# Kernel tuning notes

Hardware: AMD Instinct MI355X
Metric: run time of the kernel (lower is better)

## Reference

```python
import math
import jax
import jax.numpy as jnp
from jax import lax

D_MODEL = 1024
BATCH = 2
SEQ = 16384
DEPTH = 2

GRID_W = 64
CTX_LEN = 256
N_MOD = 9
D_FF = 2816
RMS_EPS = 1e-6
LN_EPS = 1e-5
F32 = jnp.float32
NEG_INF = -1e30

GLA_HEADS = 4
GLA_DK = 32
GLA_DV = 64
GLA_RANK = 16
GLA_GATE_TAU = 16.0
GLA_CHUNK = 64

NA_HEADS = 4
NA_DIM = 64
NA_ROWS = 8
NA_COLS = 16

DIFF_HEADS = 4
DIFF_DK = 32
DIFF_DV = 64
Q_BLOCK = 128
ROPE_BASE = 10000.0

CONV_CH = 256
CONV_K = 31

D_MIX = GLA_HEADS * GLA_DV + NA_HEADS * NA_DIM + DIFF_HEADS * DIFF_DV + CONV_CH
PROJ_SIZES = (GLA_HEADS * GLA_DK, GLA_HEADS * GLA_DK, GLA_HEADS * GLA_DV, GLA_HEADS * GLA_DV, GLA_RANK, GLA_RANK,
              NA_HEADS * NA_DIM, NA_HEADS * NA_DIM, NA_HEADS * NA_DIM,
              DIFF_HEADS * 2 * DIFF_DK, DIFF_HEADS * 2 * DIFF_DK, DIFF_HEADS * DIFF_DV,
              2 * CONV_CH)
D_PROJ = sum(PROJ_SIZES)


def rms_norm(x, w):
    xf = x.astype(F32)
    y = xf * lax.rsqrt(jnp.mean(xf * xf, axis=-1, keepdims=True) + RMS_EPS)
    return (y * w.astype(F32)).astype(x.dtype)


def layer_norm(x, g, b):
    xf = x.astype(F32)
    mu = jnp.mean(xf, axis=-1, keepdims=True)
    xc = xf - mu
    var = jnp.mean(xc * xc, axis=-1, keepdims=True)
    return (xc * lax.rsqrt(var + LN_EPS) * g.astype(F32) + b.astype(F32)).astype(x.dtype)


def modulate(x, shift, scale):
    return x * (1.0 + scale) + shift


def swiglu(h, w13, w2):
    a, u = jnp.split(h @ w13, 2, axis=-1)
    return (jax.nn.silu(a) * u) @ w2


def split_projection(z):
    offsets, acc = [], 0
    for s in PROJ_SIZES[:-1]:
        acc += s
        offsets.append(acc)
    return jnp.split(z, offsets, axis=-1)


def axial_rope_tables(seq, dim):
    t = jnp.arange(seq)
    row = (t // GRID_W).astype(F32)
    col = (t % GRID_W).astype(F32)
    half = dim // 2
    inv = 1.0 / (ROPE_BASE ** (jnp.arange(0, half, 2, dtype=F32) / half))
    ang_r = row[:, None] * inv
    ang_c = col[:, None] * inv
    ang = jnp.concatenate([ang_r, ang_r, ang_c, ang_c], axis=-1)
    return jnp.cos(ang), jnp.sin(ang)


def apply_rope(x, cos, sin):
    half = x.shape[-1] // 2

    def rot(u):
        u1, u2 = jnp.split(u, 2, axis=-1)
        return jnp.concatenate([-u2, u1], axis=-1)

    rotated = jnp.concatenate([rot(x[..., :half]), rot(x[..., half:])], axis=-1)
    cos = cos[None, :, None, :].astype(x.dtype)
    sin = sin[None, :, None, :].astype(x.dtype)
    return x * cos + rotated * sin


def softmax_attention(q, k, v):
    s = jnp.einsum('bqhd,bkhd->bhqk', q, k).astype(F32) * (q.shape[-1] ** -0.5)
    p = jax.nn.softmax(s, axis=-1).astype(v.dtype)
    return jnp.einsum('bhqk,bkhd->bqhd', p, v)


def gla_chunked(q, k, v, lg, s0):
    b_, l_, h_, dk = q.shape
    dv = v.shape[-1]
    n = l_ // GLA_CHUNK
    q, k, lg = [t.reshape(b_, n, GLA_CHUNK, h_, dk) for t in (q, k, lg)]
    v = v.reshape(b_, n, GLA_CHUNK, h_, dv)
    bcum = jnp.cumsum(lg, axis=2)
    blast = bcum[:, :, -1]
    q_in = q * jnp.exp(bcum)
    k_in = k * jnp.exp(-bcum)
    causal = jnp.tril(jnp.ones((GLA_CHUNK, GLA_CHUNK), dtype=bool))
    a = jnp.where(causal, jnp.einsum('bnihd,bnjhd->bnhij', q_in, k_in), 0.0)
    o_intra = jnp.einsum('bnhij,bnjhv->bnihv', a, v)
    k_out = k * jnp.exp(blast[:, :, None] - bcum)
    u = jnp.einsum('bnjhd,bnjhv->bnhdv', k_out, v)
    decay = jnp.exp(blast)

    def step(s, inp):
        dc, uc = inp
        return dc[..., None] * s + uc, s

    s_fin, s_prev = lax.scan(step, s0, (jnp.moveaxis(decay, 1, 0), jnp.moveaxis(u, 1, 0)))
    s_prev = jnp.moveaxis(s_prev, 0, 1)
    o_inter = jnp.einsum('bnihd,bnhdv->bnihv', q_in, s_prev)
    return (o_intra + o_inter).reshape(b_, l_, h_, dv), s_fin


def gla_final_state(k, v, lg):
    bcum = jnp.cumsum(lg, axis=1)
    kk = k * jnp.exp(bcum[:, -1:] - bcum)
    return jnp.einsum('blhd,blhv->bhdv', kk, v)


def gla_output(o, g, norm_w):
    b_, l_ = o.shape[:2]
    return rms_norm(o, norm_w).reshape(b_, l_, GLA_HEADS * GLA_DV) * jax.nn.silu(g)


def gla_group(px, pc, wa_f, ba_f, wa_b, ba_b, norm_w, ctx_out):
    def prep(p):
        q, k, v, g, a_f, a_b = p
        b_, l_ = q.shape[:2]
        q = q.reshape(b_, l_, GLA_HEADS, GLA_DK) * (GLA_DK ** -0.5)
        k = k.reshape(b_, l_, GLA_HEADS, GLA_DK)
        v = v.reshape(b_, l_, GLA_HEADS, GLA_DV)
        lg_f = (jax.nn.log_sigmoid(a_f @ wa_f + ba_f) / GLA_GATE_TAU).reshape(b_, l_, GLA_HEADS, GLA_DK)
        lg_b = (jax.nn.log_sigmoid(a_b @ wa_b + ba_b) / GLA_GATE_TAU).reshape(b_, l_, GLA_HEADS, GLA_DK)
        return q, k, v, g, lg_f, lg_b

    def flip(t):
        return jnp.flip(t, axis=1)

    qx, kx, vx, gx, fx, bx = prep(px)
    qc, kc, vc, gc, fc, bc = prep(pc)
    if ctx_out:
        zero = jnp.zeros((qc.shape[0], GLA_HEADS, GLA_DK, GLA_DV), qc.dtype)
        oc_f, sc_f = gla_chunked(qc, kc, vc, fc, zero)
        oc_b, sc_b = gla_chunked(flip(qc), flip(kc), flip(vc), flip(bc), zero)
        oc = gla_output(oc_f + flip(oc_b), gc, norm_w)
    else:
        sc_f = gla_final_state(kc, vc, fc)
        sc_b = gla_final_state(flip(kc), flip(vc), flip(bc))
        oc = None
    ox_f, _ = gla_chunked(qx, kx, vx, fx, sc_f)
    ox_b, _ = gla_chunked(flip(qx), flip(kx), flip(vx), flip(bx), sc_b)
    return gla_output(ox_f + flip(ox_b), gx, norm_w), oc


def neighborhood_attention(q, k, v, kc, vc, rpb, rows):
    b_, l_, h_, d = q.shape
    wr = min(NA_ROWS, rows)
    r = jnp.arange(rows)
    row_start = jnp.clip(r - wr // 2, 0, rows - wr)
    row_idx = row_start[:, None] + jnp.arange(wr)
    qg = q.reshape(b_, rows, GRID_W, h_, d) * (d ** -0.5)
    kg = k.reshape(b_, rows, GRID_W, h_, d)[:, row_idx]
    vg = v.reshape(b_, rows, GRID_W, h_, d)[:, row_idx]
    col = jnp.arange(GRID_W)
    col_start = jnp.clip(col - NA_COLS // 2, 0, GRID_W - NA_COLS)
    in_win = (col[None, :] >= col_start[:, None]) & (col[None, :] < col_start[:, None] + NA_COLS)
    row_off = row_idx - r[:, None] + (NA_ROWS - 1)
    col_off = jnp.clip(col[None, :] - col[:, None] + (NA_COLS - 1), 0, 2 * NA_COLS - 2)
    bias = rpb[:, row_off][..., col_off]
    bias = jnp.transpose(bias, (1, 0, 3, 2, 4)).astype(F32)
    s_win = jnp.einsum('brqhd,brikhd->brhqik', qg, kg).astype(F32) + bias
    s_win = jnp.where(in_win[:, None, :], s_win, NEG_INF)
    s_ctx = jnp.einsum('brqhd,bchd->brhqc', qg, kc).astype(F32)
    nwin = wr * GRID_W
    s = jnp.concatenate([s_win.reshape(b_, rows, h_, GRID_W, nwin), s_ctx], axis=-1)
    p = jax.nn.softmax(s, axis=-1).astype(v.dtype)
    p_win = p[..., :nwin].reshape(b_, rows, h_, GRID_W, wr, GRID_W)
    out = (jnp.einsum('brhqik,brikhd->brqhd', p_win, vg)
           + jnp.einsum('brhqc,bchd->brqhd', p[..., nwin:], vc))
    return out.reshape(b_, l_, h_ * d)


def na_group(px, pc, rpb, rows, ctx_out):
    def heads(p):
        b_, l_ = p[0].shape[:2]
        return [t.reshape(b_, l_, NA_HEADS, NA_DIM) for t in p]

    q, k, v = heads(px)
    qc, kc, vc = heads(pc)
    ox = neighborhood_attention(q, k, v, kc, vc, rpb, rows)
    if not ctx_out:
        return ox, None
    oc = softmax_attention(qc, kc, vc)
    return ox, oc.reshape(oc.shape[0], oc.shape[1], NA_HEADS * NA_DIM)


def diff_softmax_pair(q1, q2, k1, k2, v, lam):
    scale = DIFF_DK ** -0.5
    s1 = jnp.einsum('bqhd,bkhd->bhqk', q1, k1).astype(F32) * scale
    s2 = jnp.einsum('bqhd,bkhd->bhqk', q2, k2).astype(F32) * scale
    p = jax.nn.softmax(s1, axis=-1) - lam * jax.nn.softmax(s2, axis=-1)
    return jnp.einsum('bhqk,bkhd->bqhd', p.astype(v.dtype), v)


def diff_output(o, norm_w, lambda_init):
    b_, l_ = o.shape[:2]
    return (rms_norm(o, norm_w) * (1.0 - lambda_init)).reshape(b_, l_, DIFF_HEADS * DIFF_DV)


def diff_group(px, pc, lq1, lk1, lq2, lk2, norm_w, lambda_init, cos, sin, ctx_out):
    def heads(p):
        q, k, v = p
        b_, l_ = q.shape[:2]
        q = q.reshape(b_, l_, DIFF_HEADS, 2, DIFF_DK)
        k = k.reshape(b_, l_, DIFF_HEADS, 2, DIFF_DK)
        return q[..., 0, :], q[..., 1, :], k[..., 0, :], k[..., 1, :], v.reshape(b_, l_, DIFF_HEADS, DIFF_DV)

    q1, q2, k1, k2, v = heads(px)
    q1, q2, k1, k2 = [apply_rope(t, cos, sin) for t in (q1, q2, k1, k2)]
    q1c, q2c, k1c, k2c, vc = heads(pc)
    lam = (jnp.exp(jnp.sum(lq1.astype(F32) * lk1.astype(F32)))
           - jnp.exp(jnp.sum(lq2.astype(F32) * lk2.astype(F32))) + lambda_init)
    k1a = jnp.concatenate([k1c, k1], axis=1)
    k2a = jnp.concatenate([k2c, k2], axis=1)
    va = jnp.concatenate([vc, v], axis=1)
    b_, l_ = q1.shape[:2]
    nb = l_ // Q_BLOCK

    def blocks(t):
        return jnp.swapaxes(t.reshape(b_, nb, Q_BLOCK, DIFF_HEADS, DIFF_DK), 0, 1)

    o = lax.map(lambda qs: diff_softmax_pair(qs[0], qs[1], k1a, k2a, va, lam), (blocks(q1), blocks(q2)))
    o = jnp.swapaxes(o, 0, 1).reshape(b_, l_, DIFF_HEADS, DIFF_DV)
    ox = diff_output(o, norm_w, lambda_init)
    if not ctx_out:
        return ox, None
    return ox, diff_output(diff_softmax_pair(q1c, q2c, k1c, k2c, vc, lam), norm_w, lambda_init)


def conformer_conv(z, dw, dw_b, ln_g, ln_b, pw, pw_b):
    a, gte = jnp.split(z, 2, axis=-1)
    u = a * jax.nn.sigmoid(gte)
    u = lax.conv_general_dilated(u, dw[:, None, :], window_strides=(1,),
                                 padding=[(CONV_K // 2, CONV_K // 2)],
                                 dimension_numbers=('NWC', 'WIO', 'NWC'),
                                 feature_group_count=CONV_CH) + dw_b
# ... rest of the reference not shown
```

## Files before the change

kernel.hip:

```cpp
#include <hip/hip_runtime.h>
#include <hip/hip_cooperative_groups.h>
#include <cstdio>
#include <cstdint>
namespace cg = cooperative_groups;
#define MK_PER_PHASE 0
namespace pg8 {
#define PG8_LAS __attribute__((address_space(3)))
typedef unsigned short bf16_t;
typedef short bf16x8 __attribute__((ext_vector_type(8)));
typedef float f32x4 __attribute__((ext_vector_type(4)));
typedef unsigned u32x4 __attribute__((ext_vector_type(4)));
constexpr int BM = 256, BK = 64, HALF = 128, HTB = HALF * BK * 2  , STAGE_BYTES = 8 * HTB, NXCD = 8, WGM = 8;

__host__ __device__ __forceinline__ int lds_byte(int r, int c) { const int st = (r >> 4) * 2 + (c >> 5), rr = r & 15, cc = c & 31, ob = rr * 64 + cc * 2; return st * 1024 + (ob ^ (((ob >> 9) & 1) << 5)); }
__host__ __device__ __forceinline__ void stage_rc(int b, int& R, int& C) { const int st = b / 1024, sb = b % 1024, swz = sb ^ (((sb >> 9) & 1) << 5); R = (st >> 1) * 16 + swz / 64; C = (st & 1) * 32 + (swz % 64) / 2; }
__host__ __device__ __forceinline__ int perm32(int rho) { const int n = rho >> 4, i = rho & 15; return 8 * (i >> 2) + 4 * n + (i & 3); }

struct Unit { int pm, pn; };
struct Gemm { const bf16_t* A; const bf16_t* Bt; int M, N, K; };

struct StaticOrder {
    int nM, nN, nwg, G, c;
    __host__ __device__ void init(int M, int N, int G_, int c_) { nM = M / BM; nN = N / BM; nwg = nM * nN; G = G_; c = c_; }
    __host__ __device__ bool next(int i, Unit& u) const {
// ... 65 lines not shown
        for (int t = 0; t < nt; t += 2) {
            const bool last = (t == nt - 2);
            const char* a1 = cA + (size_t)(t + 1) * kstep;
            const char* a2 = last ? nA : cA + (size_t)(t + 2) * kstep; const char* b2 = last ? nB : cB + (size_t)(t + 2) * kstep;
            const char* a3 = a2 + kstep; const char* b3 = b2 + kstep;
            if (last && has_next) S.a_ready(nxt);
            if constexpr (SP2) {
            PG8_LDB(B0, 0, 0); PG8_LDB(B1, 0, 1); PG8_SCHED; PG8_LDA(At, 0, 0); PG8_STAGE(PG8_SA(1, 1), a1 + hstep, voffA);
            PG8_WAIT_V(8); PG8_WAIT_L(0); PG8_BAR; PG8_MMA(0, 0, At, B0); PG8_MMA(0, 1, At, B1); PG8_BAR; PG8_SCHED;
            PG8_LDA(At, 0, 1); PG8_STAGE(PG8_SB(0, 0), b2, voffB); PG8_STAGE(PG8_SB(0, 1), b2 + hstep, voffB); PG8_STAGE(PG8_SA(0, 0), a2, voffA);
            PG8_WAIT_V(8); PG8_WAIT_L(0); PG8_BAR; PG8_MMA(1, 0, At, B0); PG8_MMA(1, 1, At, B1); PG8_BAR; PG8_SCHED;
            PG8_LDB(B0, 1, 0); PG8_LDB(B1, 1, 1); PG8_SCHED; PG8_LDA(At, 1, 0); PG8_STAGE(PG8_SA(0, 1), a2 + hstep, voffA);
            PG8_WAIT_V(8); PG8_WAIT_L(0); PG8_BAR; PG8_MMA(0, 0, At, B0); PG8_MMA(0, 1, At, B1); PG8_BAR; PG8_SCHED;
            PG8_LDA(At, 1, 1); PG8_STAGE(PG8_SB(1, 0), b3, voffB); PG8_STAGE(PG8_SB(1, 1), b3 + hstep, voffB); PG8_STAGE(PG8_SA(1, 0), a3, voffA);
            PG8_WAIT_V(8); PG8_WAIT_L(0); PG8_BAR; PG8_MMA(1, 0, At, B0); PG8_MMA(1, 1, At, B1); PG8_BAR; PG8_SCHED;
            } else {
            PG8_LDB(B0, 0, 0); PG8_SCHED; PG8_LDA(At, 0, 0); PG8_STAGE(PG8_SA(1, 1), a1 + hstep, voffA);
            PG8_WAIT_L(8); PG8_BAR; PG8_WAIT_L(0); PG8_MMA(0, 0, At, B0); PG8_BAR; PG8_SCHED;
            PG8_LDB(B1, 0, 1); PG8_STAGE(PG8_SB(0, 0), b2, voffB);
            PG8_BAR; PG8_WAIT_L(0); PG8_MMA(0, 1, At, B1); PG8_BAR;
            PG8_LDA(At, 0, 1); PG8_STAGE(PG8_SA(0, 0), a2, voffA);
            PG8_BAR; PG8_WAIT_L(0); PG8_MMA(1, 0, At, B0); PG8_BAR; PG8_SCHED;
            PG8_STAGE(PG8_SB(0, 1), b2 + hstep, voffB);
            PG8_WAIT_V(6); PG8_BAR; PG8_MMA(1, 1, At, B1); PG8_BAR;
            PG8_LDB(B0, 1, 0); PG8_SCHED; PG8_LDA(At, 1, 0); PG8_STAGE(PG8_SA(0, 1), a2 + hstep, voffA);
            PG8_WAIT_L(8); PG8_BAR; PG8_WAIT_L(0); PG8_MMA(0, 0, At, B0); PG8_BAR; PG8_SCHED;
            PG8_LDB(B1, 1, 1); PG8_STAGE(PG8_SB(1, 0), b3, voffB);
            PG8_BAR; PG8_WAIT_L(0); PG8_MMA(0, 1, At, B1); PG8_BAR;
            PG8_LDA(At, 1, 1); PG8_STAGE(PG8_SA(1, 0), a3, voffA);
            PG8_BAR; PG8_WAIT_L(0); PG8_MMA(1, 0, At, B0); PG8_BAR; PG8_SCHED;
            PG8_STAGE(PG8_SB(1, 1), b3 + hstep, voffB);
            PG8_WAIT_V(6); PG8_BAR; PG8_MMA(1, 1, At, B1); PG8_BAR;
            }
        }
        if constexpr (ALIGN_EPI) { if (wr == 0) PG8_BAR; }
        if constexpr (!Epi::AFTER_DRAIN) { E(acc, cur, wr, wc, fr, fq); S.done(cur); }
        if (!has_next) break;
#pragma unroll
        for (int a = 0; a < 2; ++a)
#pragma unroll
            for (int b = 0; b < 2; ++b)
#pragma unroll
                for (int m = 0; m < 4; ++m)
#pragma unroll
                    for (int n = 0; n < 2; ++n) acc[a][b][m][n] = (f32x4){0.f, 0.f, 0.f, 0.f};
        cur = nxt; cA = nA; cB = nB; ++ui;
        if constexpr (ALIGN_EPI) { if (wr == 1) PG8_BAR; }
    }
    PG8_WAIT_V(0);
    if constexpr (!ALIGN_EPI) { if (wr == 0) PG8_BAR; }
    PG8_BAR;
    if constexpr (Epi::AFTER_DRAIN) { E.fused(acc, cur, wr, wc, fr, fq, lds, wid, lane); S.done(cur); }
#undef PG8_SA
#undef PG8_SB
#undef PG8_STAGE
#undef PG8_LDA
#undef PG8_LDB
#undef PG8_MMA
#undef PG8_WAIT_V
#undef PG8_WAIT_L
#undef PG8_BAR
#undef PG8_SCHED
}
}

#define LAS __attribute__((address_space(3)))
typedef unsigned short u16;
typedef unsigned char uchar;
typedef short bf16x8 __attribute__((ext_vector_type(8)));
typedef short s16x4 __attribute__((ext_vector_type(4)));
typedef float f32x4 __attribute__((ext_vector_type(4)));
typedef unsigned u32x4 __attribute__((ext_vector_type(4)));
typedef unsigned u32x2 __attribute__((ext_vector_type(2)));

constexpr int D = 1024, SEQ = 16384, CTXL = 256, DFF = 2816, DPROJ = 2848, NPROJ = 3072;
constexpr int MX = 2 * SEQ, MC = 2 * CTXL, MT = MX + MC;
constexpr int NKEY = CTXL + SEQ, NCH = NKEY / 64;
constexpr int C_GQ = 0, C_GK = 128, C_GV = 256, C_GG = 512, C_AF = 768, C_NQ = 800, C_NK = 1056, C_NV = 1312, C_DQ = 1568, C_DK = 1824, C_DV = 2080, C_CA = 2336, C_CG = 2592;
constexpr float LOG2E = 1.4426950408889634f;

constexpr size_t MiB = 1u << 20;
constexpr size_t WS_CTL = 0, WS_MOD = 1 * MiB, WS_MISC = 1 * MiB + 512 * 1024, WS_HC = 2 * MiB, WS_PWT = 4 * MiB, WS_W13 = 8 * MiB, WS_W2 = 52 * MiB, WS_WIN = 74 * MiB,
                 WS_WOUT = 86 * MiB, WS_A = 90 * MiB, WS_X = 155 * MiB, WS_VTD = 336 * MiB, WS_VTN = 353 * MiB, WS_U = 370 * MiB, WS_DEC = 403 * MiB, WS_BC = 404 * MiB, WS_END = 437 * MiB;
constexpr int LDS_BYTES = 131072;
constexpr int NPHASE = 26;

struct Args { const float* in[33]; float* out; unsigned char* ws; int ph_lo, ph_hi; };

enum { I_X = 0, I_C, I_CTX, I_CCTX, I_ADAW, I_ADAB, I_NF1, I_F1W13, I_F1W2, I_NMIX, I_WIN, I_WAF, I_BAF, I_WAB, I_BAB, I_GNORM, I_RPB, I_LQ1, I_LK1, I_LQ2, I_LK2, I_DNORM,
       I_CDW, I_CDWB, I_CLNG, I_CLNB, I_CPW, I_CPWB, I_WOUT, I_NF2, I_F2W13, I_F2W2, I_FNORM };

__device__ __forceinline__ float bf2f(unsigned short h) { return __uint_as_float(((unsigned)h) << 16); }
__device__ __forceinline__ unsigned short f2bf(float f) { unsigned u = __float_as_uint(f); return (unsigned short)((u + 0x7fffu + ((u >> 16) & 1u)) >> 16); }
__device__ __forceinline__ unsigned pk2(float lo, float hi) { return (unsigned)f2bf(lo) | ((unsigned)f2bf(hi) << 16); }
__device__ __forceinline__ float wave_sum(float v) {
#pragma unroll
    for (int o = 1; o < 64; o <<= 1) v += __shfl_xor(v, o);
    return v;
}
__device__ __forceinline__ float silu_f(float x) { return x * __builtin_amdgcn_rcpf(1.0f + __expf(-x)); }
#define WAVE_SYNC() do { asm volatile("s_waitcnt lgkmcnt(0)" ::: "memory"); __builtin_amdgcn_wave_barrier(); } while (0)
__device__ __forceinline__ int row_of(int b, int c, int tk) { return (c < 4) ? (MX + b * CTXL + c * 64 + tk) : (b * SEQ + (c - 4) * 64 + tk); }
__device__ __forceinline__ float* hrow(const Args& a, int row) { return (row < MX) ? (a.out + (size_t)row * D) : ((float*)(a.ws + WS_HC) + (size_t)(row - MX) * D); }
__device__ __forceinline__ const float* modp(const Args& a, int layer, int g, int j) { return (const float*)(a.ws + WS_MOD) + ((size_t)(layer * 3 + g) * 9 + j) * D; }

struct EpiSwiglu {
    static constexpr bool PERM = true, AFTER_DRAIN = false;
    u16* O;
    __device__ __forceinline__ void operator()(const f32x4 (&acc)[2][2][4][2], const pg8::Unit& u, int wr, int wc, int fr, int fq) const {
        const int row0 = u.pm * 256 + wr * 64 + fr, col0 = u.pn * 128 + wc * 32 + 8 * fq;
#pragma unroll
        for (int ai = 0; ai < 2; ++ai)
#pragma unroll
            for (int m = 0; m < 4; ++m) {
                u16* rowp = O + (size_t)(row0 + ai * 128 + m * 16) * DFF + col0;
                const f32x4 a0 = acc[ai][0][m][0], a1 = acc[ai][0][m][1], u0 = acc[ai][1][m][0], u1 = acc[ai][1][m][1];
                float h[8];
#pragma unroll
                for (int e = 0; e < 4; ++e) { h[e] = silu_f(a0[e]) * u0[e]; h[4 + e] = silu_f(a1[e]) * u1[e]; }
                u32x4 w; w.x = pg8::cvt_pk_bf16(h[0], h[1]); w.y = pg8::cvt_pk_bf16(h[2], h[3]); w.z = pg8::cvt_pk_bf16(h[4], h[5]); w.w = pg8::cvt_pk_bf16(h[6], h[7]);
                *(u32x4*)rowp = w;
            }
    }
};
struct EpiResid {
    static constexpr bool PERM = false, AFTER_DRAIN = false;
    float* hx; float* hc; const float* gate0;
    float coef;
    __device__ __forceinline__ void operator()(const f32x4 (&acc)[2][2][4][2], const pg8::Unit& u, int wr, int wc, int fr, int fq) const {
        const int g = u.pm < 64 ? 0 : (u.pm < 128 ? 1 : 2);
        float* base = (u.pm < 128) ? (hx + (size_t)u.pm * 256 * D) : (hc + (size_t)(u.pm - 128) * 256 * D);
        const int row0 = wr * 64 + fr, col0 = u.pn * 256 + wc * 32 + 4 * fq;
        const float* gate = gate0 + (size_t)g * 9 * D;
        f32x4 gv[2][2];
#pragma unroll
        for (int bj = 0; bj < 2; ++bj)
#pragma unroll
            for (int n = 0; n < 2; ++n) gv[bj][n] = *(const f32x4*)(gate + col0 + bj * 128 + n * 16) * coef;
#pragma unroll
        for (int ai = 0; ai < 2; ++ai)
#pragma unroll
            for (int m = 0; m < 4; ++m) {
                float* rowp = base + (size_t)(row0 + ai * 128 + m * 16) * D + col0;
#pragma unroll
                for (int bj = 0; bj < 2; ++bj)
#pragma unroll
                    for (int n = 0; n < 2; ++n) { f32x4* p = (f32x4*)(rowp + bj * 128 + n * 16); *p = *p + gv[bj][n] * acc[ai][bj][m][n]; }
            }
    }
};
struct EpiProj {
    static constexpr bool PERM = true, AFTER_DRAIN = false;
    u16* O;
    __device__ __forceinline__ void operator()(const f32x4 (&acc)[2][2][4][2], const pg8::Unit& u, int wr, int wc, int fr, int fq) const {
        const int row0 = u.pm * 256 + wr * 64 + fr, col0 = u.pn * 256 + wc * 32 + 8 * fq;
#pragma unroll
        for (int ai = 0; ai < 2; ++ai)
#pragma unroll
            for (int m = 0; m < 4; ++m) {
                u16* rowp = O + (size_t)(row0 + ai * 128 + m * 16) * DPROJ;
#pragma unroll
                for (int bj = 0; bj < 2; ++bj) {
                    const int col = col0 + bj * 128;
                    if (col < DPROJ) {
                        const f32x4 v0 = acc[ai][bj][m][0], v1 = acc[ai][bj][m][1];
                        u32x4 w; w.x = pg8::cvt_pk_bf16(v0[0], v0[1]); w.y = pg8::cvt_pk_bf16(v0[2], v0[3]); w.z = pg8::cvt_pk_bf16(v1[0], v1[1]); w.w = pg8::cvt_pk_bf16(v1[2], v1[3]);
                        *(u32x4*)(rowp + col) = w;
// ... 459 lines not shown
    int t0, L, rowbase;
    if (unit < 1024) { const int b = unit >> 9; t0 = (unit & 511) * 32; L = SEQ; rowbase = b * SEQ; }
    else { const int uu = unit - 1024, b = uu >> 3; t0 = (uu & 7) * 32; L = CTXL; rowbase = MX + b * CTXL; }
    const u16* P = (const u16*)(a.ws + WS_X);
    float* Ub = (float*)lds;
    float* Y = (float*)(lds + 65536);
    u16* Z = (u16*)(lds + 98304);
    for (int i = tid; i < 62 * 64; i += 512) {
        const int p = i >> 6, c4 = (i & 63) * 4, t = t0 - 15 + p;
        f32x4 u = (f32x4){0.f, 0.f, 0.f, 0.f};
        if (t >= 0 && t < L) {
            const u16* pr = P + (size_t)(rowbase + t) * DPROJ;
            const s16x4 av = *(const s16x4*)(pr + C_CA + c4), gv = *(const s16x4*)(pr + C_CG + c4);
#pragma unroll
            for (int e = 0; e < 4; ++e) { const float g = bf2f((u16)gv[e]); u[e] = bf2f((u16)av[e]) / (1.0f + __expf(-g)); }
        }
        *(f32x4*)(Ub + p * 256 + c4) = u;
    }
    __syncthreads();
    {
        const int c = tid & 255, th = tid >> 8;
        const float* dw = a.in[I_CDW] + (size_t)layer * 31 * 256 + c;
        float w[31];
#pragma unroll
        for (int k = 0; k < 31; ++k) w[k] = dw[k * 256];
        const float bias = a.in[I_CDWB][layer * 256 + c];
        float uw[46];
#pragma unroll
        for (int i = 0; i < 46; ++i) uw[i] = Ub[(th * 16 + i) * 256 + c];
#pragma unroll
        for (int tt = 0; tt < 16; ++tt) {
            float acc = bias;
#pragma unroll
            for (int k = 0; k < 31; ++k) acc += w[k] * uw[tt + k];
            Y[(th * 16 + tt) * 256 + c] = acc;
        }
    }
    __syncthreads();
    {
        const f32x4 g4 = *(const f32x4*)(a.in[I_CLNG] + layer * 256 + lane * 4), b4 = *(const f32x4*)(a.in[I_CLNB] + layer * 256 + lane * 4);
#pragma unroll
        for (int q = 0; q < 4; ++q) {
            const int t = wave * 4 + q;
            const f32x4 v = *(const f32x4*)(Y + t * 256 + lane * 4);
            const float mu = wave_sum((v.x + v.y) + (v.z + v.w)) * (1.0f / 256.0f);
            const f32x4 dlt = v - mu;
            const float var = wave_sum((dlt.x * dlt.x + dlt.y * dlt.y) + (dlt.z * dlt.z + dlt.w * dlt.w)) * (1.0f / 256.0f);
            const float rs = rsqrtf(var + 1e-5f);
            float z[4];
#pragma unroll
            for (int e = 0; e < 4; ++e) z[e] = silu_f(dlt[e] * rs * g4[e] + b4[e]);
            u32x2 w; w.x = pk2(z[0], z[1]); w.y = pk2(z[2], z[3]);
            *(u32x2*)(Z + t * 264 + lane * 4) = w;
        }
    }
    __syncthreads();
    {
        f32x4 acc[2][2];
#pragma unroll
        for (int i = 0; i < 2; ++i)
#pragma unroll
            for (int j = 0; j < 2; ++j) acc[i][j] = (f32x4){0.f, 0.f, 0.f, 0.f};
#pragma unroll
        for (int ks = 0; ks < 8; ++ks) {
            bf16x8 zf[2];
#pragma unroll
            for (int tb = 0; tb < 2; ++tb) zf[tb] = *(const bf16x8*)(Z + (tb * 16 + fr) * 264 + ks * 32 + fq * 8);
#pragma unroll
            for (int nbi = 0; nbi < 2; ++nbi)
#pragma unroll
                for (int tb = 0; tb < 2; ++tb) acc[nbi][tb] = __builtin_amdgcn_mfma_f32_16x16x32_bf16(wf[nbi][ks], zf[tb], acc[nbi][tb], 0, 0, 0);
        }
        u16* MIX = (u16*)(a.ws + WS_A);
#pragma unroll
        for (int nbi = 0; nbi < 2; ++nbi) {
            const int n0 = (wave * 2 + nbi) * 16 + fq * 4;
            const f32x4 pb = *(const f32x4*)(a.in[I_CPWB] + layer * 256 + n0);
#pragma unroll
            for (int tb = 0; tb < 2; ++tb) {
                const int row = rowbase + t0 + tb * 16 + fr;
                u32x2 w; w.x = pk2(acc[nbi][tb][0] + pb[0], acc[nbi][tb][1] + pb[1]); w.y = pk2(acc[nbi][tb][2] + pb[2], acc[nbi][tb][3] + pb[3]);
                *(u32x2*)(MIX + (size_t)row * D + 768 + n0) = w;
            }
        }
    }
    __syncthreads();
}

typedef float f32x2_t __attribute__((ext_vector_type(2)));
typedef __bf16 bf16x2_t __attribute__((ext_vector_type(2)));
__device__ __forceinline__ unsigned cvtpk_s(float lo, float hi) { f32x2_t v = {lo, hi}; bf16x2_t b = __builtin_convertvector(v, bf16x2_t); return __builtin_bit_cast(unsigned, b); }
__device__ __forceinline__ bf16x8 pack8(const f32x4& p0, const f32x4& p1) {
    u32x4 w; w.x = cvtpk_s(p0[0], p0[1]); w.y = cvtpk_s(p0[2], p0[3]); w.z = cvtpk_s(p1[0], p1[1]); w.w = cvtpk_s(p1[2], p1[3]);
    return __builtin_bit_cast(bf16x8, w);
}
__device__ __forceinline__ bf16x8 load_scaled8(const u16* p, float sc, float& n2) {
    const bf16x8 raw = *(const bf16x8*)p; bf16x8 o;
#pragma unroll
    for (int i = 0; i < 8; ++i) { const u16 r = f2bf(bf2f((u16)raw[i]) * sc); const float f = bf2f(r); n2 += f * f; o[i] = (short)r; }
    return o;
}

__device__ __forceinline__ void diff_unit(const Args& a, int layer, int b, int h, int q0row, int ntiles, uchar* lds) {
    int tid = threadIdx.x; asm volatile("" : "+v"(tid)); const int lane = tid & 63, wave = tid >> 6, fr = lane & 15, fq = lane >> 4;
    const u16* P = (const u16*)(a.ws + WS_X);
    const u16* VTD = (const u16*)(a.ws + WS_VTD) + (size_t)(b * 4 + h) * 64 * NKEY;
    const unsigned* ctl = (const unsigned*)(a.ws + WS_CTL) + layer * 64;
    u16* Ks = (u16*)lds;
    u16* Vs = (u16*)(lds + 2 * 64 * 64 * 2);
    const float C2 = 0.17677669529663687f * LOG2E;
    bf16x8 qf[2][2]; float negb[2][2];
#pragma unroll
    for (int qb = 0; qb < 2; ++qb)
#pragma unroll
        for (int s = 0; s < 2; ++s) {
            const int row = q0row + wave * 32 + qb * 16 + fr; float n2 = 0.f;
            qf[qb][s] = load_scaled8(P + (size_t)row * DPROJ + C_DQ + h * 64 + s * 32 + fq * 8, C2, n2);
            n2 += __shfl_xor(n2, 16); n2 += __shfl_xor(n2, 32);
            const float km = __uint_as_float(ctl[(b * 4 + h) * 2 + s]);
            negb[qb][s] = -sqrtf(n2 * km);
        }
    f32x4 O[2][2][4], Ls[2][2];
    const bf16x8 ones = (bf16x8){(short)0x3F80, (short)0x3F80, (short)0x3F80, (short)0x3F80, (short)0x3F80, (short)0x3F80, (short)0x3F80, (short)0x3F80};
#pragma unroll
    for (int qb = 0; qb < 2; ++qb)
#pragma unroll
        for (int s = 0; s < 2; ++s) { Ls[qb][s] = (f32x4){0.f, 0.f, 0.f, 0.f};
#pragma unroll
            for (int dvb = 0; dvb < 4; ++dvb) O[qb][s][dvb] = (f32x4){0.f, 0.f, 0.f, 0.f}; }
    const int sr = tid >> 3, pc = tid & 7;
    auto kaddr = [&](int t) -> const u16* { const int krow = (t < 4) ? (MX + b * CTXL + t * 64 + sr) : (b * SEQ + (t - 4) * 64 + sr); return P + (size_t)krow * DPROJ + C_DK + h * 64 + pc * 8; };
    auto vaddr = [&](int t) -> const u16* { return VTD + (size_t)sr * NKEY + t * 64 + pc * 8; };
    auto compute_tile = [&](const u16* Kb, const u16* Vb) {
        f32x4 S0[2][2], S1[2][2];
        bf16x8 pfr[2][2];
        bf16x8 vfr[4];
#define DIFF_QK(g) do { const int i_ = (g) >> 1, s_ = (g) & 1; \
            const bf16x8 kf0 = *(const bf16x8*)(Kb + ((2 * i_) * 16 + fr) * 64 + (((s_ * 4 + fq) ^ (fr >> 1)) * 8)), kf1 = *(const bf16x8*)(Kb + ((2 * i_ + 1) * 16 + fr) * 64 + (((s_ * 4 + fq) ^ (fr >> 1)) * 8)); \
            _Pragma("unroll") for (int qb = 0; qb < 2; ++qb) { const float nb = negb[qb][s_]; const f32x4 c0 = (f32x4){nb, nb, nb, nb}; \
                S0[(g) & 1][qb] = __builtin_amdgcn_mfma_f32_16x16x32_bf16(kf0, qf[qb][s_], c0, 0, 0, 0); \
                S1[(g) & 1][qb] = __builtin_amdgcn_mfma_f32_16x16x32_bf16(kf1, qf[qb][s_], c0, 0, 0, 0); } } while (0)
#define DIFF_EXP(g) do { _Pragma("unroll") for (int qb = 0; qb < 2; ++qb) { f32x4 e0, e1; \
                _Pragma("unroll") for (int j = 0; j < 4; ++j) { e0[j] = __builtin_amdgcn_exp2f(S0[(g) & 1][qb][j]); e1[j] = __builtin_amdgcn_exp2f(S1[(g) & 1][qb][j]); } \
                pfr[(g) & 1][qb] = pack8(e0, e1); } } while (0)
#define DIFF_VLOAD(i_) do { _Pragma("unroll") for (int dvb = 0; dvb < 4; ++dvb) { const u16* vp = Vb + (dvb * 16 + fr) * 72 + (2 * (i_)) * 16 + fq * 4; \
                const s16x4 lo = *(const s16x4*)vp, hi = *(const s16x4*)(vp + 16); vfr[dvb] = __builtin_shufflevector(lo, hi, 0, 1, 2, 3, 4, 5, 6, 7); } } while (0)
#define DIFF_PV(g) do { const int s_ = (g) & 1; \
            _Pragma("unroll") for (int qb = 0; qb < 2; ++qb) Ls[qb][s_] = __builtin_amdgcn_mfma_f32_16x16x32_bf16(ones, pfr[(g) & 1][qb], Ls[qb][s_], 0, 0, 0); \
            _Pragma("unroll") for (int dvb = 0; dvb < 4; ++dvb) _Pragma("unroll") for (int qb = 0; qb < 2; ++qb) \
                O[qb][s_][dvb] = __builtin_amdgcn_mfma_f32_16x16x32_bf16(vfr[dvb], pfr[(g) & 1][qb], O[qb][s_][dvb], 0, 0, 0); } while (0)
        DIFF_QK(0); DIFF_VLOAD(0);
        DIFF_QK(1); DIFF_EXP(0);
        DIFF_QK(2); DIFF_EXP(1); DIFF_PV(0);
        DIFF_QK(3); DIFF_EXP(2); DIFF_PV(1); DIFF_VLOAD(1);
        DIFF_EXP(3); DIFF_PV(2);
        DIFF_PV(3);
#undef DIFF_QK
#undef DIFF_EXP
#undef DIFF_VLOAD
#undef DIFF_PV
    };
    bf16x8 kA = *(const bf16x8*)kaddr(0), vA = *(const bf16x8*)vaddr(0), kB = *(const bf16x8*)kaddr(1), vB = *(const bf16x8*)vaddr(1);
    __syncthreads();
#pragma unroll 1
    for (int t = 0; t < ntiles; t += 2) {
        *(bf16x8*)(Ks + sr * 64 + ((pc ^ ((sr >> 1) & 7)) * 8)) = kA; *(bf16x8*)(Vs + sr * 72 + pc * 8) = vA;
// ... 163 lines not shown
    __syncthreads();
#pragma unroll 1
    for (int t = 0; t < ntiles; ++t) {
        u16* Kb = Ks + (t & 1) * 64 * 64; u16* Vb = Vs + (t & 1) * 64 * 72;
        *(bf16x8*)(Kb + sr * 64 + ((pc ^ ((sr >> 1) & 7)) * 8)) = kreg; *(bf16x8*)(Vb + sr * 72 + pc * 8) = vreg;
        __syncthreads();
        if (t + 1 < ntiles) { kreg = *(const bf16x8*)kaddr(t + 1); vreg = *(const bf16x8*)vaddr(t + 1); }
        const bool win = t < nwin; const int kr = lo + t;
        if (win && (kr < rsw || kr > rsw + 7)) continue;
        float bl[3][4];
        if (win) {
#pragma unroll
            for (int dl = 0; dl < 3; ++dl)
#pragma unroll
                for (int j = 0; j < 4; ++j) { const int co = min(max(16 * (dl - 1) + fq * 4 + j - fr + 15, 0), 30); bl[dl][j] = rpb[(kr - r + 7) * 31 + co] * LOG2E; }
        }
#pragma unroll
        for (int i = 0; i < 2; ++i) {
            bf16x8 kf[2][2], vf[4];
#pragma unroll
            for (int kbb = 0; kbb < 2; ++kbb)
#pragma unroll
                for (int ks = 0; ks < 2; ++ks) kf[kbb][ks] = *(const bf16x8*)(Kb + ((2 * i + kbb) * 16 + fr) * 64 + (((ks * 4 + fq) ^ (fr >> 1)) * 8));
#pragma unroll
            for (int dvb = 0; dvb < 4; ++dvb) { const u16* vp = Vb + (dvb * 16 + fr) * 72 + (2 * i) * 16 + fq * 4;
                const s16x4 vlo = *(const s16x4*)vp, vhi = *(const s16x4*)(vp + 16); vf[dvb] = __builtin_shufflevector(vlo, vhi, 0, 1, 2, 3, 4, 5, 6, 7); }
#pragma unroll
            for (int qq = 0; qq < 2; ++qq) {
                const int qblk = 2 * QH + qq;
                if (win && ((qblk == 0 && i == 1) || (qblk == 3 && i == 0))) continue;
                f32x4 p[2];
#pragma unroll
                for (int kbb = 0; kbb < 2; ++kbb) {
                    const int kb = 2 * i + kbb, dl = kb - qblk;
                    if (win && (dl < -1 || dl > 1)) { p[kbb] = (f32x4){0.f, 0.f, 0.f, 0.f}; continue; }
                    f32x4 acc;
#pragma unroll
                    for (int j = 0; j < 4; ++j) {
                        float iv = negb[qq];
                        if (win) { const int idx = (qq * 4 + kb) * 4 + j; const bool inw = (mlo >> idx) & 1u;
                            iv = inw ? (bl[(dl + 1) < 0 ? 0 : ((dl + 1) > 2 ? 2 : (dl + 1))][j] + negb[qq]) : -1e30f; }
                        acc[j] = iv;
                    }
#pragma unroll
                    for (int ks = 0; ks < 2; ++ks) acc = __builtin_amdgcn_mfma_f32_16x16x32_bf16(kf[kbb][ks], qf[qq][ks], acc, 0, 0, 0);
#pragma unroll
                    for (int j = 0; j < 4; ++j) acc[j] = __builtin_amdgcn_exp2f(acc[j]);
                    ls[qq] += (acc[0] + acc[1]) + (acc[2] + acc[3]);
                    p[kbb] = acc;
                }
                const bf16x8 pf = pack8(p[0], p[1]);
#pragma unroll
                for (int dvb = 0; dvb < 4; ++dvb) O[qq][dvb] = __builtin_amdgcn_mfma_f32_16x16x32_bf16(vf[dvb], pf, O[qq][dvb], 0, 0, 0);
            }
        }
    }
    u16* MIX = (u16*)(a.ws + WS_A);
#pragma unroll
    for (int qq = 0; qq < 2; ++qq) {
        const int qblk = 2 * QH + qq;
        float l = ls[qq]; l += __shfl_xor(l, 16); l += __shfl_xor(l, 32);
        const float il = 1.0f / l; const int qrow = b * SEQ + r * 64 + qblk * 16 + fr;
#pragma unroll
        for (int dvb = 0; dvb < 4; ++dvb) {
            u32x2 w; w.x = pk2(O[qq][dvb][0] * il, O[qq][dvb][1] * il); w.y = pk2(O[qq][dvb][2] * il, O[qq][dvb][3] * il);
            *(u32x2*)(MIX + (size_t)qrow * D + 256 + h * 64 + dvb * 16 + fq * 4) = w;
        }
    }
}


#ifndef PROBE_DIFF
#define PROBE_DIFF 1
#endif
#ifndef PROBE_NA
#define PROBE_NA 1
#endif
#ifndef PROBE_G13
#define PROBE_G13 1
#endif
#ifndef PROBE_G1
#define PROBE_G1 1
#endif
#ifndef PROBE_CONV
#define PROBE_CONV 1
#endif
#ifndef PROBE_G3
#define PROBE_G3 1
#endif
#ifndef PROBE_NORM
#define PROBE_NORM 1
#endif
template <int PHMASK, int PH> __device__ __forceinline__ void phase_body(const Args& a, unsigned char* lds) {
    int tid = threadIdx.x; asm volatile("" : "+v"(tid)); const int lane = tid & 63, wave = __builtin_amdgcn_readfirstlane(tid >> 6), G = gridDim.x, bid = blockIdx.x;
    u16* const Abuf = (u16*)(a.ws + WS_A);
    u16* const Xbuf = (u16*)(a.ws + WS_X);
    if constexpr (PH == 0) { if constexpr ((PHMASK & 1) != 0) phase_prep(a, lds); }
    else if constexpr (PH == NPHASE - 1) { if constexpr ((PHMASK & 2) != 0) phase_final(a); }
    else {
        constexpr int layer = (PH - 1) / 12, sp = (PH - 1) % 12;
        constexpr bool last = (layer == 1);
        constexpr int Mpost = last ? MX : MT;
        if constexpr (sp == 0) { if constexpr ((PHMASK & 2) != 0) for (int rep = 0; rep < PROBE_NORM; ++rep) phase_norm(a, layer, 0, MT, layer == 0); }
        if constexpr (sp == 3) { if constexpr ((PHMASK & 2) != 0) for (int rep = 0; rep < PROBE_NORM; ++rep) phase_norm(a, layer, 1, MT, false); }
        if constexpr (sp == 9) { if constexpr ((PHMASK & 2) != 0) for (int rep = 0; rep < PROBE_NORM; ++rep) phase_norm(a, layer, 2, Mpost, false); }
        if constexpr ((sp == 1 || sp == 10) && (PHMASK & 4)) {
            const int M = (sp == 1) ? MT : Mpost;
            pg8::Gemm g{Abuf, (const u16*)(a.ws + WS_W13) + (size_t)(layer * 2 + (sp == 1 ? 0 : 1)) * 2 * DFF * D, M, 2 * DFF, D};
            pg8::StaticOrder S; S.init(M, 2 * DFF, G, bid);
            EpiSwiglu E{Xbuf};
            for (int rep = 0; rep < PROBE_G13; ++rep) pg8::gemm_phase<EpiSwiglu, pg8::StaticOrder, true, true>((LAS unsigned char*)lds, g, S, E);
        }
        if constexpr ((sp == 2 || sp == 11) && (PHMASK & 4)) {
            const int M = (sp == 2) ? MT : Mpost;
            pg8::Gemm g{Xbuf, (const u16*)(a.ws + WS_W2) + (size_t)(layer * 2 + (sp == 2 ? 0 : 1)) * D * DFF, M, D, DFF};
            pg8::StaticOrder S; S.init(M, D, G, bid);
            EpiResid E{a.out, (float*)(a.ws + WS_HC), modp(a, layer, 0, sp == 2 ? 2 : 8), 0.5f};
            pg8::gemm_phase<EpiResid, pg8::StaticOrder, true, true>((LAS unsigned char*)lds, g, S, E);
        }
        if constexpr (sp == 4 && (PHMASK & 4)) {
            pg8::Gemm g{Abuf, (const u16*)(a.ws + WS_WIN) + (size_t)layer * NPROJ * D, MT, NPROJ, D};
            pg8::StaticOrder S; S.init(MT, NPROJ, G, bid);
            EpiProj E{Xbuf};
            pg8::gemm_phase<EpiProj, pg8::StaticOrder, true, true>((LAS unsigned char*)lds, g, S, E);
        }
        if constexpr (sp == 5) {
            if constexpr ((PHMASK & 8) != 0) for (int u = bid; u < 2 * NCH; u += G) prep_unit(a, layer, u, lds);
            __syncthreads();
            if constexpr ((PHMASK & 16) != 0) for (int rep = 0; rep < PROBE_G1; ++rep) {
                const int gw = bid * 8 + wave, NGW = G * 8;
                for (int wu = gw; wu < 4096; wu += NGW) {
                    const int dir = wu & 1, h = (wu >> 1) & 3, xc = (wu >> 3) & 255, b = wu >> 11;
                    gla_g1_wave(a, layer, b, xc + 4, h, dir, lds + wave * 16384, lane);
                }
                for (int j = 0; j < 64; ++j) if ((j * 32) % NGW == gw) {
                    const int dir = j & 1, h = (j >> 1) & 3, c = (j >> 3) & 3, b = j >> 5;
                    gla_g1_wave(a, layer, b, c, h, dir, lds + wave * 16384, lane);
                }
            }
            __syncthreads();
            const int ncu = last ? 1024 : 1040;
            if constexpr ((PHMASK & 32) != 0) {
                bf16x8 wf[2][8];
                { const u16* PWT = (const u16*)(a.ws + WS_PWT) + (size_t)layer * 256 * 256; const int fr = lane & 15, fq = lane >> 4;
#pragma unroll
                  for (int nbi = 0; nbi < 2; ++nbi)
#pragma unroll
                    for (int ks = 0; ks < 8; ++ks) wf[nbi][ks] = *(const bf16x8*)(PWT + (size_t)((wave * 2 + nbi) * 16 + fr) * 256 + ks * 32 + fq * 8); }
                for (int rep = 0; rep < PROBE_CONV; ++rep) for (int u = bid; u < ncu; u += G) conv_unit(a, layer, u, lds, wf);
            }
        }
        if constexpr (sp == 6) {
            if constexpr ((PHMASK & 64) != 0) gla_scan(a, lds);
            if constexpr ((PHMASK & 128) != 0) for (int rep = 0; rep < PROBE_NA; ++rep) for (int u = bid; u < 512; u += G) { const int uu = u >> 1; if (u & 1) na_unit<1>(a, layer, uu >> 7, (uu >> 5) & 3, uu & 31, lds); else na_unit<0>(a, layer, uu >> 7, (uu >> 5) & 3, uu & 31, lds); }
            if constexpr ((PHMASK & 128) != 0 && !last) for (int wu = bid * 8 + wave; wu < 2 * 4 * 16; wu += G * 8) na_wave(a, layer, true, wu, lane);
            if constexpr ((PHMASK & 256) != 0) for (int rep = 0; rep < PROBE_DIFF; ++rep) for (int u = bid; u < 512; u += G) { const int b = u >> 8, h = (u >> 6) & 3, qb = u & 63; diff_unit(a, layer, b, h, b * SEQ + qb * 256, NCH, lds); }
            if constexpr ((PHMASK & 256) != 0 && !last) for (int u = bid; u < 8; u += G) { const int b = u >> 2, h = u & 3; diff_unit(a, layer, b, h, MX + b * CTXL, 4, lds); }
        }
        if constexpr (sp == 7) {
            __syncthreads();
            if constexpr ((PHMASK & 512) != 0) for (int rep = 0; rep < PROBE_G3; ++rep) for (int wu = bid * 8 + wave; wu < 2 * NCH * 4; wu += G * 8) { const int c = (wu >> 2) % NCH; if (last && c < 4) continue; gla_g3_wave(a, layer, wu, lds + wave * 16384, lane); }
        }
        if constexpr (sp == 8 && (PHMASK & 4)) {
            pg8::Gemm g{Abuf, (const u16*)(a.ws + WS_WOUT) + (size_t)layer * D * D, Mpost, D, D};
            pg8::StaticOrder S; S.init(Mpost, D, G, bid);
            EpiResid E{a.out, (float*)(a.ws + WS_HC), modp(a, layer, 0, 5), 1.0f};
            pg8::gemm_phase<EpiResid, pg8::StaticOrder, true, true>((LAS unsigned char*)lds, g, S, E);
        }
    }
}
template <int PHMASK, int PH> __device__ __forceinline__ void run_phase(const Args& a, int lo, int hi, unsigned char* lds, cg::grid_group& grid) {
    if (lo <= PH && PH < hi) { if (PH > lo) grid.sync(); phase_body<PHMASK, PH>(a, lds); }
}
template <int PHMASK> __device__ __forceinline__ void run_phases(const Args& a, unsigned char* lds) {
    cg::grid_group grid = cg::this_grid();
    const int lo = a.ph_lo, hi = a.ph_hi;
#define RP(k) run_phase<PHMASK, k>(a, lo, hi, lds, grid);
    RP(0) RP(1) RP(2) RP(3) RP(4) RP(5) RP(6) RP(7) RP(8) RP(9) RP(10) RP(11) RP(12) RP(13) RP(14) RP(15) RP(16) RP(17) RP(18) RP(19) RP(20) RP(21) RP(22) RP(23) RP(24) RP(25)
#undef RP
}
extern __shared__ __attribute__((aligned(16))) unsigned char dyn_lds[];
template <int PM> __global__ void __launch_bounds__(512, 2) part_fwd(Args a) { run_phases<PM>(a, dyn_lds); }
#ifndef MK_PER_PHASE
#define MK_PER_PHASE 0
#endif
#if !MK_PER_PHASE
__global__ void __launch_bounds__(512, 2) mega_fwd(Args a) { run_phases<0xFFFF>(a, dyn_lds); }
#define MAIN_KERNEL mega_fwd
#else
#define MAIN_KERNEL part_fwd<4>
#endif
#ifndef MK_PER_PHASE
#define MK_PER_PHASE 0
#endif
extern "C" void kernel_launch(void* const* d_in, const int* in_sizes, int n_in, void* d_out, int out_size, void* d_ws, size_t ws_size, hipStream_t stream) {
    static int grid = 0;
    if (grid == 0) {
        if (n_in != 33 || ws_size < WS_END) { fprintf(stderr, "kernel_launch: unexpected n_in %d / ws_size %zu (need %zu)\n", n_in, ws_size, (size_t)WS_END); grid = -1; return; }
        int dev = 0, cus = 0, per_cu = 0;
        hipGetDevice(&dev); hipDeviceGetAttribute(&cus, hipDeviceAttributeMultiprocessorCount, dev);
        if (hipFuncSetAttribute((const void*)MAIN_KERNEL, hipFuncAttributeMaxDynamicSharedMemorySize, LDS_BYTES) != hipSuccess) { fprintf(stderr, "kernel_launch: hipFuncSetAttribute failed\n"); grid = -1; return; }
#if MK_PER_PHASE
        (void)hipFuncSetAttribute((const void*)part_fwd<1>, hipFuncAttributeMaxDynamicSharedMemorySize, LDS_BYTES); (void)hipFuncSetAttribute((const void*)part_fwd<2>, hipFuncAttributeMaxDynamicSharedMemorySize, LDS_BYTES);
        (void)hipFuncSetAttribute((const void*)part_fwd<4>, hipFuncAttributeMaxDynamicSharedMemorySize, LDS_BYTES); (void)hipFuncSetAttribute((const void*)part_fwd<56>, hipFuncAttributeMaxDynamicSharedMemorySize, LDS_BYTES);
        (void)hipFuncSetAttribute((const void*)part_fwd<448>, hipFuncAttributeMaxDynamicSharedMemorySize, LDS_BYTES); (void)hipFuncSetAttribute((const void*)part_fwd<512>, hipFuncAttributeMaxDynamicSharedMemorySize, LDS_BYTES);
#endif
        if (hipOccupancyMaxActiveBlocksPerMultiprocessor(&per_cu, (const void*)MAIN_KERNEL, 512, LDS_BYTES) != hipSuccess || per_cu < 1) { fprintf(stderr, "kernel_launch: occupancy query says %d\n", per_cu); per_cu = 1; }
        (void)hipGetLastError();
        grid = cus;
    }
    if (grid < 0) return;
    hipMemsetAsync((char*)d_ws + WS_CTL, 0, 4096, stream);
    Args a{};
    for (int i = 0; i < 33; ++i) a.in[i] = (const float*)d_in[i];
    a.out = (float*)d_out; a.ws = (unsigned char*)d_ws;
#if MK_PER_PHASE
    for (int ph = 0; ph < NPHASE; ++ph) {
        a.ph_lo = ph; a.ph_hi = ph + 1;
        const int sp = (ph == 0 || ph == NPHASE - 1) ? -1 : (ph - 1) % 12;
        if (ph == 0) hipLaunchKernelGGL(part_fwd<1>, dim3(grid), dim3(512), LDS_BYTES, stream, a);
        else if (sp == -1 || sp == 0 || sp == 3 || sp == 9) hipLaunchKernelGGL(part_fwd<2>, dim3(grid), dim3(512), LDS_BYTES, stream, a);
        else if (sp == 5) hipLaunchKernelGGL(part_fwd<56>, dim3(grid), dim3(512), LDS_BYTES, stream, a);
        else if (sp == 6) hipLaunchKernelGGL(part_fwd<448>, dim3(grid), dim3(512), LDS_BYTES, stream, a);
        else if (sp == 7) hipLaunchKernelGGL(part_fwd<512>, dim3(grid), dim3(512), LDS_BYTES, stream, a);
        else hipLaunchKernelGGL(part_fwd<4>, dim3(grid), dim3(512), LDS_BYTES, stream, a);
    }
#else
    a.ph_lo = 0; a.ph_hi = NPHASE;
    void* args[] = {&a};
    hipError_t e = hipLaunchCooperativeKernel((const void*)mega_fwd, dim3(grid), dim3(512), args, LDS_BYTES, stream);
    if (e != hipSuccess) fprintf(stderr, "kernel_launch: cooperative launch failed: %s (grid %d)\n", hipGetErrorString(e), grid);
#endif
}
```

Baseline: 6.446 ms.

## Replace cooperative grid.sync with hierarchical per-XCD atomic barrier

Swaps the cooperative-groups grid barrier between phases for a two-level barrier. Blocks first count arrivals per XCD, then one leader per XCD joins a top-level counter, and the other blocks spin on a per-XCD generation word. The first phase transition still uses grid.sync so that each XCD's block count can be learned and cached in LDS. The goal is to cut barrier latency and cross-die atomic traffic across the many phases, at the cost of extra LDS, a larger memset of control words, and hand-written fence and timeout logic that could hide ordering bugs.

```diff
diff --git a/kernel.hip b/kernel.hip
--- a/kernel.hip
+++ b/kernel.hip
@@ -171,7 +171,7 @@
 constexpr size_t MiB = 1u << 20;
 constexpr size_t WS_CTL = 0, WS_MOD = 1 * MiB, WS_MISC = 1 * MiB + 512 * 1024, WS_HC = 2 * MiB, WS_PWT = 4 * MiB, WS_W13 = 8 * MiB, WS_W2 = 52 * MiB, WS_WIN = 74 * MiB,
                  WS_WOUT = 86 * MiB, WS_A = 90 * MiB, WS_X = 155 * MiB, WS_VTD = 336 * MiB, WS_VTN = 353 * MiB, WS_U = 370 * MiB, WS_DEC = 403 * MiB, WS_BC = 404 * MiB, WS_END = 437 * MiB;
-constexpr int LDS_BYTES = 131072;
+constexpr int LDS_BYTES = 131072 + 256;
 constexpr int NPHASE = 26;
 
 struct Args { const float* in[33]; float* out; unsigned char* ws; int ph_lo, ph_hi; };
@@ -797,6 +797,73 @@
                 u32x2 w; w.x = pk2(acc[nbi][tb][0] + pb[0], acc[nbi][tb][1] + pb[1]); w.y = pk2(acc[nbi][tb][2] + pb[2], acc[nbi][tb][3] + pb[3]);
                 *(u32x2*)(MIX + (size_t)row * D + 768 + n0) = w;
             }
+        }
+    }
+    __syncthreads();
+}
+#define XB_TMO      128
+#define XB_XCNT(j)  (256  + 64 * (j))
+#define XB_XSUB(j)  (1280 + 64 * (j))
+#define XB_XGEN(j)  (2304 + 64 * (j))
+#define XB_TOP      3328
+#define XB_TOPGEN   3392
+#define XCD_BAR_WORDS 3456
+#define XB_SPIN_CAP (1u << 18)
+
+__device__ __forceinline__ unsigned xb_ld(unsigned* p)              { return __hip_atomic_load(p, __ATOMIC_RELAXED, __HIP_MEMORY_SCOPE_AGENT); }
+__device__ __forceinline__ unsigned xb_add(unsigned* p, unsigned v) { return __hip_atomic_fetch_add(p, v, __ATOMIC_RELAXED, __HIP_MEMORY_SCOPE_AGENT); }
+__device__ __forceinline__ unsigned xb_xcc_id() { return (unsigned)__builtin_amdgcn_s_getreg((3 << 11) | 20) & 0xFu; }
+#define XB_SPIN(cond, bar) do { unsigned _sp = 0; while (cond) { __builtin_amdgcn_s_sleep(1); \
+    if ((++_sp & 255u) == 0u) { if (xb_ld(&(bar)[XB_TMO])) break; if (_sp > XB_SPIN_CAP) { atomicAdd(&(bar)[XB_TMO], 1u); break; } } } } while (0)
+
+struct XcdBarrier {
+    unsigned* bar; unsigned x;
+    volatile LAS unsigned* st;
+};
+
+__device__ __forceinline__ XcdBarrier xcd_barrier_post(unsigned* bar, volatile LAS unsigned* st) {
+    XcdBarrier b; b.bar = bar; b.x = xb_xcc_id(); b.st = st;
+    if (threadIdx.x == 0) (void)xb_add(&bar[XB_XCNT(b.x)], 1u);
+    return b;
+}
+__device__ __forceinline__ void xcd_barrier_complete(unsigned* bar, unsigned x, unsigned& nloc, unsigned& nx) {
+    const unsigned G = gridDim.x * gridDim.y * gridDim.z;
+    unsigned sum, cnt, mine, sp = 0u;
+    for (;;) {
+        sum = 0u; cnt = 0u; mine = 0u;
+#pragma unroll
+        for (unsigned j = 0; j < 16; ++j) { const unsigned c = xb_ld(&bar[XB_XCNT(j)]); sum += c; cnt += (c > 0u) ? 1u : 0u; mine = (j == x) ? c : mine; }
+        if (sum == G) break;
+        __builtin_amdgcn_s_sleep(1);
+        if ((++sp & 255u) == 0u) { if (xb_ld(&bar[XB_TMO])) break; if (sp > XB_SPIN_CAP) { atomicAdd(&bar[XB_TMO], 1u); break; } }
+    }
+    nloc = mine > 0u ? mine : 1u; nx = cnt > 0u ? cnt : 1u;
+}
+
+__device__ __forceinline__ void xcd_barrier(const XcdBarrier& b) {
+    asm volatile("s_waitcnt vmcnt(0)" ::: "memory");
+    __syncthreads();
+    if (threadIdx.x == 0) {
+        unsigned* bar = b.bar;
+        __builtin_amdgcn_s_waitcnt(0);
+        unsigned nloc = b.st[0], nx = b.st[1];
+        if (nloc == 0u) { xcd_barrier_complete(bar, b.x, nloc, nx); b.st[0] = nloc; b.st[1] = nx; }
+        const unsigned old = xb_add(&bar[XB_XSUB(b.x)], 1u);
+        const unsigned gen = old / nloc;
+        if (old + 1u == (gen + 1u) * nloc) {
+            __builtin_amdgcn_fence(__ATOMIC_RELEASE, "agent");
+            asm volatile("s_waitcnt vmcnt(0)" ::: "memory");
+            const unsigned og = xb_add(&bar[XB_TOP], 1u);
+            const unsigned tg = og / nx;
+            if (og + 1u == (tg + 1u) * nx) xb_add(&bar[XB_TOPGEN], 1u);
+            else XB_SPIN(xb_ld(&bar[XB_TOPGEN]) == tg, bar);
+            __builtin_amdgcn_fence(__ATOMIC_ACQUIRE, "agent");
+            xb_add(&bar[XB_XGEN(b.x)], 1u);
+            asm volatile("s_waitcnt vmcnt(0)" ::: "memory");
+        } else {
+            XB_SPIN(xb_ld(&bar[XB_XGEN(b.x)]) == gen, bar);
+            __builtin_amdgcn_fence(__ATOMIC_ACQUIRE, "agent");
+            asm volatile("s_waitcnt vmcnt(0)" ::: "memory");
         }
     }
     __syncthreads();
@@ -1126,6 +1193,12 @@
 #ifndef PROBE_G1
 #define PROBE_G1 1
 #endif
+#ifndef PROBE_PREP
+#define PROBE_PREP 1
+#endif
+#ifndef PROBE_SYNC
+#define PROBE_SYNC 0
+#endif
 #ifndef PROBE_CONV
 #define PROBE_CONV 1
 #endif
@@ -1139,7 +1212,7 @@
     int tid = threadIdx.x; asm volatile("" : "+v"(tid)); const int lane = tid & 63, wave = __builtin_amdgcn_readfirstlane(tid >> 6), G = gridDim.x, bid = blockIdx.x;
     u16* const Abuf = (u16*)(a.ws + WS_A);
     u16* const Xbuf = (u16*)(a.ws + WS_X);
-    if constexpr (PH == 0) { if constexpr ((PHMASK & 1) != 0) phase_prep(a, lds); }
+    if constexpr (PH == 0) { if constexpr ((PHMASK & 1) != 0) for (int rep = 0; rep < PROBE_PREP; ++rep) phase_prep(a, lds); }
     else if constexpr (PH == NPHASE - 1) { if constexpr ((PHMASK & 2) != 0) phase_final(a); }
     else {
         constexpr int layer = (PH - 1) / 12, sp = (PH - 1) % 12;
@@ -1213,13 +1286,17 @@
         }
     }
 }
-template <int PHMASK, int PH> __device__ __forceinline__ void run_phase(const Args& a, int lo, int hi, unsigned char* lds, cg::grid_group& grid) {
-    if (lo <= PH && PH < hi) { if (PH > lo) grid.sync(); phase_body<PHMASK, PH>(a, lds); }
+template <int PHMASK, int PH> __device__ __forceinline__ void run_phase(const Args& a, int lo, int hi, unsigned char* lds, cg::grid_group& grid, const XcdBarrier& bar) {
+    if (lo <= PH && PH < hi) { if (PH > lo) { if (PH == lo + 1) grid.sync(); else xcd_barrier(bar); } phase_body<PHMASK, PH>(a, lds); }
 }
 template <int PHMASK> __device__ __forceinline__ void run_phases(const Args& a, unsigned char* lds) {
     cg::grid_group grid = cg::this_grid();
     const int lo = a.ph_lo, hi = a.ph_hi;
-#define RP(k) run_phase<PHMASK, k>(a, lo, hi, lds, grid);
+    volatile LAS unsigned* st = (volatile LAS unsigned*)((LAS unsigned char*)lds + 131072);
+    if (threadIdx.x < 2) st[threadIdx.x] = 0u;
+    __syncthreads();
+    const XcdBarrier bar = xcd_barrier_post((unsigned*)(a.ws + WS_CTL) + 16384, st);
+#define RP(k) run_phase<PHMASK, k>(a, lo, hi, lds, grid, bar);
     RP(0) RP(1) RP(2) RP(3) RP(4) RP(5) RP(6) RP(7) RP(8) RP(9) RP(10) RP(11) RP(12) RP(13) RP(14) RP(15) RP(16) RP(17) RP(18) RP(19) RP(20) RP(21) RP(22) RP(23) RP(24) RP(25)
 #undef RP
 }
@@ -1254,7 +1331,7 @@
         grid = cus;
     }
     if (grid < 0) return;
-    hipMemsetAsync((char*)d_ws + WS_CTL, 0, 4096, stream);
+    (void)hipMemsetAsync((char*)d_ws + WS_CTL, 0, 131072, stream);
     Args a{};
     for (int i = 0; i < 33; ++i) a.in[i] = (const float*)d_in[i];
     a.out = (float*)d_out; a.ws = (unsigned char*)d_ws;
```

New measurement: 6.024 ms. -6.6%, faster.
